# Kernel optimization log

Hardware: AMD Instinct MI355X
Metric: run time of the kernel (lower is better)

## Reference

```python
import jax
import jax.numpy as jnp
from jax import lax

D_MODEL = 1024
BATCH = 16
SEQ = 256
DEPTH = 4
DEC_BATCH = 4
DEC_SEQ = 1024
PAST_LEN = 256

GRID_W = 64
N_MIXERS = 3
N_MLA_LAYERS = (DEPTH + 2) // 3
N_GMLP_LAYERS = (DEPTH + 1) // 3
N_SWA_LAYERS = DEPTH // 3
ALPHA = (2.0 * DEPTH) ** 0.25
BETA = (8.0 * DEPTH) ** -0.25
MLA_HEADS = 8
MLA_Q_LORA = 384
MLA_KV_LORA = 256
MLA_NOPE = 128
MLA_ROPE = 64
MLA_V = 128
GM_FF = 6 * D_MODEL
GM_HALF = GM_FF // 2
GM_GROUPS = 8
CHUNK = 128
SWA_HEADS = 16
SWA_KV_HEADS = 4
SWA_HEAD_DIM = 64
WINDOW = 128
BAND = 128
N_EXPERTS = 16
EXPERT_FF = 2 * D_MODEL
EC_CAPACITY = 2
Q_BLOCK = 128
ROPE_BASE = 10000.0
NEG_INF = -1e30
EPS = 1e-6
F32 = jnp.float32


def rms_norm(x, gain):
    x32 = x.astype(F32)
    y = x32 * lax.rsqrt(jnp.mean(x32 * x32, axis=-1, keepdims=True) + EPS)
    return y.astype(x.dtype) * gain


def layer_norm(x, gain, bias=None):
    x32 = x.astype(F32)
    mu = jnp.mean(x32, axis=-1, keepdims=True)
    var = jnp.mean(jnp.square(x32 - mu), axis=-1, keepdims=True)
    y = ((x32 - mu) * lax.rsqrt(var + EPS)).astype(x.dtype) * gain
    return y if bias is None else y + bias


def modulation(cond, w, b):
    m = jax.nn.silu(cond) @ w + b
    return jnp.split(m[:, None, :], 6, axis=-1)


def axial_rope(x):
    L, d = x.shape[1], x.shape[-1]
    rows = L // GRID_W
    t_row = jnp.repeat(jnp.arange(rows), GRID_W).astype(F32)
    t_col = jnp.tile(jnp.arange(GRID_W), rows).astype(F32)
    n_freq = d // 4
    inv_freq = ROPE_BASE ** (-jnp.arange(n_freq, dtype=F32) / n_freq)

    def rot(xa, t):
        ang = t[:, None] * inv_freq[None, :]
        cos = jnp.cos(ang)[None, :, None, :]
        sin = jnp.sin(ang)[None, :, None, :]
        x1, x2 = jnp.split(xa, 2, axis=-1)
        return jnp.concatenate([x1 * cos - x2 * sin, x2 * cos + x1 * sin], axis=-1)

    xr, xc = jnp.split(x.astype(F32), 2, axis=-1)
    return jnp.concatenate([rot(xr, t_row), rot(xc, t_col)], axis=-1).astype(x.dtype)


def dense_attn(q, k, v, scale, sink=None):
    B, Lq, Hk, G, dk = q.shape
    nq = Lq // Q_BLOCK
    qb = jnp.moveaxis(q.reshape(B, nq, Q_BLOCK, Hk, G, dk), 1, 0)

    def one_block(qi):
        s = jnp.einsum('bqhgd,bkhd->bhgqk', qi, k).astype(F32) * scale
        if sink is not None:
            sk = jnp.broadcast_to(sink.astype(F32)[None, :, :, None, None], s.shape[:-1] + (1,))
            p = jax.nn.softmax(jnp.concatenate([s, sk], axis=-1), axis=-1)[..., :-1]
        else:
            p = jax.nn.softmax(s, axis=-1)
        return jnp.einsum('bhgqk,bkhd->bqhgd', p.astype(v.dtype), v)

    o = lax.map(one_block, qb)
    return jnp.moveaxis(o, 0, 1).reshape(B, Lq, Hk * G * v.shape[-1])


def window_attn(q, k, v, k_ctx, v_ctx, sink, scale):
    B, L, Hk, G, d = q.shape
    Lc = k_ctx.shape[1]
    nb = L // BAND
    qb = q.reshape(B, nb, BAND, Hk, G, d)

    def band(t):
        tp = jnp.pad(t, ((0, 0), (BAND, BAND), (0, 0), (0, 0))).reshape(B, nb + 2, BAND, Hk, t.shape[-1])
        return jnp.concatenate([tp[:, :-2], tp[:, 1:-1], tp[:, 2:]], axis=2)

    kb, vb = band(k), band(v)
    qi = jnp.arange(BAND)[:, None]
    kj = jnp.arange(3 * BAND)[None, :]
    rel = kj - BAND - qi
    kpos = jnp.arange(nb)[:, None, None] * BAND + kj[None] - BAND
    valid = (jnp.abs(rel) <= WINDOW)[None] & (kpos >= 0) & (kpos < L)

    s_loc = jnp.einsum('bnqhgd,bnkhd->bnhgqk', qb, kb).astype(F32) * scale
    s_loc = jnp.where(valid[None, :, None, None], s_loc, NEG_INF)
    s_ctx = jnp.einsum('bnqhgd,bchd->bnhgqc', qb, k_ctx).astype(F32) * scale
    s_sink = jnp.broadcast_to(sink.astype(F32)[None, None, :, :, None, None], s_loc.shape[:-1] + (1,))
    p = jax.nn.softmax(jnp.concatenate([s_loc, s_ctx, s_sink], axis=-1), axis=-1)
    p_loc = p[..., :3 * BAND].astype(v.dtype)
    p_ctx = p[..., 3 * BAND:3 * BAND + Lc].astype(v.dtype)
    o = (jnp.einsum('bnhgqk,bnkhd->bnqhgd', p_loc, vb)
         + jnp.einsum('bnhgqc,bchd->bnqhgd', p_ctx, v_ctx))
    return o.reshape(B, L, Hk * G * d)


def mla_project(h, w_in, q_gain, kv_gain, w_q_up):
    z = h @ w_in
    c_q, c_kv, k_pe = jnp.split(z, [MLA_Q_LORA, MLA_Q_LORA + MLA_KV_LORA], axis=-1)
    q = jnp.einsum('blr,rhd->blhd', rms_norm(c_q, q_gain), w_q_up)
    return q, rms_norm(c_kv, kv_gain), k_pe


def mla_keys_values(c_kv, k_pe, w_kv_up):
    kv = jnp.einsum('blr,rhd->blhd', c_kv, w_kv_up)
    k_nope, v = jnp.split(kv, [MLA_NOPE], axis=-1)
    k_rope = jnp.broadcast_to(k_pe[:, :, None, :], k_nope.shape[:3] + (MLA_ROPE,))
    return jnp.concatenate([k_nope, k_rope], axis=-1), v


def mla_context(h, w_in, q_gain, kv_gain, w_q_up, w_kv_up, w_out):
    q, c_kv, k_pe = mla_project(h, w_in, q_gain, kv_gain, w_q_up)
    k, v = mla_keys_values(c_kv, k_pe, w_kv_up)
    o = dense_attn(q[:, :, :, None, :], k, v, (MLA_NOPE + MLA_ROPE) ** -0.5)
    return o @ w_out, c_kv, k_pe


def mla_latent(h, ckv_ctx, kpe_ctx, w_in, q_gain, kv_gain, w_q_up, w_kv_up, w_out):
    q, c_kv, k_pe = mla_project(h, w_in, q_gain, kv_gain, w_q_up)
    q = jnp.concatenate([q[..., :MLA_NOPE], axial_rope(q[..., MLA_NOPE:])], axis=-1)
    k_pe = axial_rope(k_pe[:, :, None, :])[:, :, 0, :]
    k_lat, v_lat = mla_keys_values(c_kv, k_pe, w_kv_up)
    k_ctx, v_ctx = mla_keys_values(ckv_ctx, kpe_ctx, w_kv_up)
    k = jnp.concatenate([k_ctx, k_lat], axis=1)
    v = jnp.concatenate([v_ctx, v_lat], axis=1)
    o = dense_attn(q[:, :, :, None, :], k, v, (MLA_NOPE + MLA_ROPE) ** -0.5)
    return o @ w_out


def gmlp(h, w_in, v_gain, w_s, b_s, w_out):
    B, L, _ = h.shape
    z = jax.nn.gelu(h @ w_in)
    u, v = jnp.split(z, 2, axis=-1)
    v = layer_norm(v, v_gain)
    nc = L // CHUNK
    v = v.reshape(B, nc, CHUNK, GM_GROUPS, GM_HALF // GM_GROUPS)
    mixed = jnp.einsum('gnm,bkmgc->bkngc', w_s, v) + b_s.T[None, None, :, :, None]
    return (u * mixed.reshape(B, L, GM_HALF)) @ w_out


def swa_project(h, w_qkv):
    B, L, _ = h.shape
    qkv = h @ w_qkv
    q, k, v = jnp.split(qkv, [SWA_HEADS * SWA_HEAD_DIM, (SWA_HEADS + SWA_KV_HEADS) * SWA_HEAD_DIM], axis=-1)
    return (q.reshape(B, L, SWA_HEADS, SWA_HEAD_DIM),
            k.reshape(B, L, SWA_KV_HEADS, SWA_HEAD_DIM),
            v.reshape(B, L, SWA_KV_HEADS, SWA_HEAD_DIM))


def swa_context(h, w_qkv, sink, w_out):
    B, L, _ = h.shape
    q, k, v = swa_project(h, w_qkv)
    G = SWA_HEADS // SWA_KV_HEADS
    o = dense_attn(q.reshape(B, L, SWA_KV_HEADS, G, SWA_HEAD_DIM), k, v,
                   SWA_HEAD_DIM ** -0.5, sink.reshape(SWA_KV_HEADS, G))
    return o @ w_out, k, v


def swa_latent(h, k_ctx, v_ctx, w_qkv, sink, w_out):
    B, L, _ = h.shape
    q, k, v = swa_project(h, w_qkv)
    q, k = axial_rope(q), axial_rope(k)
    G = SWA_HEADS // SWA_KV_HEADS
    o = window_attn(q.reshape(B, L, SWA_KV_HEADS, G, SWA_HEAD_DIM), k, v, k_ctx, v_ctx,
                    sink.reshape(SWA_KV_HEADS, G), SWA_HEAD_DIM ** -0.5)
    return o @ w_out


def ec_moe(h, router, w_gate, w_up, w_down):
    x = h.reshape(-1, h.shape[-1])
    n_tok = x.shape[0]
    cap = EC_CAPACITY * n_tok // N_EXPERTS
    aff = jax.nn.softmax((x @ router).astype(F32), axis=-1)
    gate, idx = lax.top_k(aff.T, cap)
    xe = x[idx]
    hid = jax.nn.silu(jnp.einsum('ecd,edf->ecf', xe, w_gate)) * jnp.einsum('ecd,edf->ecf', xe, w_up)
    ye = jnp.einsum('ecf,efd->ecd', hid, w_down) * gate[..., None].astype(x.dtype)
    out = jnp.zeros_like(x).at[idx.reshape(-1)].add(ye.reshape(-1, x.shape[-1]))
    return out.reshape(h.shape)


def setup_inputs(seed: int = 0) -> dict:
    key = jax.random.key(seed)
    keys = jax.random.split(key, 40)
    counter = iter(range(40))

    def nrm(shape, scale=1.0):
        return jax.random.normal(keys[next(counter)], shape, F32) * scale

    d = D_MODEL
    return {
        'x_prompt': nrm((BATCH, SEQ, d)),
        'x_sample': nrm((DEC_BATCH, DEC_SEQ, d)),
        'cache_mla_ckv': nrm((DEC_BATCH, N_MLA_LAYERS, PAST_LEN, MLA_KV_LORA)),
        'cache_mla_kpe': nrm((DEC_BATCH, N_MLA_LAYERS, PAST_LEN, MLA_ROPE)),
        'cache_swa_k': nrm((DEC_BATCH, N_SWA_LAYERS, PAST_LEN, SWA_KV_HEADS, SWA_HEAD_DIM)),
        'cache_swa_v': nrm((DEC_BATCH, N_SWA_LAYERS, PAST_LEN, SWA_KV_HEADS, SWA_HEAD_DIM)),
        'c': nrm((DEC_BATCH, d)),
        'c_ctx': nrm((d,)),
        'mod_w': nrm((DEPTH, d, 6 * d), 0.5 * d ** -0.5),
        'mod_b': nrm((DEPTH, 6 * d), 0.02),
        'ln_gain': 1.0 + nrm((DEPTH, 2, d), 0.02),
        'ln_bias': nrm((DEPTH, 2, d), 0.02),
        'mla_w_in': nrm((N_MLA_LAYERS, d, MLA_Q_LORA + MLA_KV_LORA + MLA_ROPE), d ** -0.5),
        'mla_q_gain': 1.0 + nrm((N_MLA_LAYERS, MLA_Q_LORA), 0.02),
        'mla_kv_gain': 1.0 + nrm((N_MLA_LAYERS, MLA_KV_LORA), 0.02),
        'mla_w_q_up': nrm((N_MLA_LAYERS, MLA_Q_LORA, MLA_HEADS, MLA_NOPE + MLA_ROPE), MLA_Q_LORA ** -0.5),
        'mla_w_kv_up': nrm((N_MLA_LAYERS, MLA_KV_LORA, MLA_HEADS, MLA_NOPE + MLA_V), MLA_KV_LORA ** -0.5),
        'mla_w_out': nrm((N_MLA_LAYERS, MLA_HEADS * MLA_V, d), BETA * (MLA_HEADS * MLA_V) ** -0.5),
        'gm_w_in': nrm((N_GMLP_LAYERS, d, GM_FF), d ** -0.5),
        'gm_v_gain': 1.0 + nrm((N_GMLP_LAYERS, GM_HALF), 0.02),
        'gm_w_s': nrm((N_GMLP_LAYERS, GM_GROUPS, CHUNK, CHUNK), 0.5 * CHUNK ** -0.5),
        'gm_b_s': 1.0 + nrm((N_GMLP_LAYERS, GM_GROUPS, CHUNK), 0.1),
        'gm_w_out': nrm((N_GMLP_LAYERS, GM_HALF, d), BETA * GM_HALF ** -0.5),
        'swa_w_qkv': nrm((N_SWA_LAYERS, d, (SWA_HEADS + 2 * SWA_KV_HEADS) * SWA_HEAD_DIM), d ** -0.5),
        'swa_sink': nrm((N_SWA_LAYERS, SWA_HEADS), 0.5),
# ... rest of the reference not shown
```

## Files before the change

kernel.hip:

```cpp
#include <hip/hip_runtime.h>
#include <stdint.h>
#include <stdio.h>

#ifndef N_LAUNCH_PER_PHASE
#define N_LAUNCH_PER_PHASE 0
#endif

#define DEVI __device__ __forceinline__
#define LAS __attribute__((address_space(3)))
typedef unsigned short bf16_t;
typedef short bf16x8 __attribute__((ext_vector_type(8)));
typedef float f32x4 __attribute__((ext_vector_type(4)));
typedef float f32x2 __attribute__((ext_vector_type(2)));
typedef unsigned u32x4 __attribute__((ext_vector_type(4)));
typedef unsigned u32x2 __attribute__((ext_vector_type(2)));
typedef LAS unsigned char lds_t;

constexpr int D = 1024;
constexpr int NTOK = 8192, NPR = 4096;
constexpr int NROWS_KV = 9216;
constexpr int DEPTH = 4;
constexpr float ALPHA_F = 1.681792830507429f;
constexpr float EPS_F = 1e-6f;
constexpr float LOG2E = 1.4426950408889634f;
// ... 123 lines not shown
            const unsigned og = xb_add(&bar[XB_TOP], 1u);
            const unsigned tg = og / nx;
            if (og + 1u == (tg + 1u) * nx) xb_add(&bar[XB_TOPGEN], 1u);
            else XB_SPIN(xb_ld(&bar[XB_TOPGEN]) == tg, bar);
            __builtin_amdgcn_fence(__ATOMIC_ACQUIRE, "agent");
            xb_add(&bar[XB_XGEN(b.x)], 1u);
            asm volatile("s_waitcnt vmcnt(0)" ::: "memory");
        } else {
            XB_SPIN(xb_ld(&bar[XB_XGEN(b.x)]) == gen, bar);
            __builtin_amdgcn_fence(__ATOMIC_ACQUIRE, "agent");
            asm volatile("s_waitcnt vmcnt(0)" ::: "memory");
        }
    }
    __syncthreads();
}

typedef __bf16 bf16x2_t __attribute__((ext_vector_type(2)));
DEVI unsigned pk_bf16(float lo, float hi) {
    f32x2 f = {lo, hi}; bf16x2_t v = __builtin_convertvector(f, bf16x2_t); unsigned r; __builtin_memcpy(&r, &v, 4); return r; }
DEVI float bf_lo(unsigned w) { return __uint_as_float(w << 16); }
DEVI float bf_hi(unsigned w) { return __uint_as_float(w & 0xffff0000u); }
DEVI bf16x8 lds_ld128(lds_t* p) { return *(LAS bf16x8*)p; }
DEVI void lds_st128(lds_t* p, u32x4 v) { *(LAS u32x4*)p = v; }
DEVI float wave_sum(float v) {
#pragma unroll
    for (int o = 32; o >= 1; o >>= 1) v += __shfl_xor(v, o);
    return v;
}
DEVI float fexp2(float x) { return __builtin_amdgcn_exp2f(x); }
DEVI float frcp(float x) { return __builtin_amdgcn_rcpf(x); }
DEVI float silu_f(float x) { return x * frcp(1.0f + fexp2(-LOG2E * x)); }
DEVI float gelu_tanh_f(float x) {
    const float y = 0.7978845608028654f * (x + 0.044715f * x * x * x);
    const float e = fexp2((2.0f * LOG2E) * y);
    const float t = 1.0f - 2.0f * frcp(e + 1.0f);
    return 0.5f * x * (1.0f + t);
}
DEVI int cond_of_row(int row) { return row < NPR ? 0 : 1 + ((row - NPR) >> 10); }

struct Params {
    const float *x_prompt, *x_sample, *cache_ckv, *cache_kpe, *cache_k, *cache_v, *c, *c_ctx, *mod_w, *mod_b, *ln_gain, *ln_bias,
        *mla_w_in, *mla_q_gain, *mla_kv_gain, *mla_w_q_up, *mla_w_kv_up, *mla_w_out,
        *gm_w_in, *gm_v_gain, *gm_w_s, *gm_b_s, *gm_w_out, *swa_w_qkv, *swa_sink, *swa_w_out,
        *moe_router, *moe_w_gate, *moe_w_up, *moe_w_down;
    float* out;
    unsigned* bar;
// ... 288 lines not shown
        if (rem >= 2) asm volatile("s_waitcnt vmcnt(8)" ::: "memory");
        else if (rem == 1) asm volatile("s_waitcnt vmcnt(4)" ::: "memory");
        else asm volatile("s_waitcnt vmcnt(0)" ::: "memory");
        asm volatile("s_waitcnt lgkmcnt(0)" ::: "memory");
        __builtin_amdgcn_s_barrier();
        asm volatile("" ::: "memory");
        if (t + 3 < nk2) { lds_t* st = lds + ((t + 3) & 3) * STAGE; xd.issue(t + 3, st, tid); wd.issue(t + 3, st + XB, tid); }
        lds_t* cur = lds + (t & 3) * STAGE;
        gemm_compute32<BM, TRANS>(cur, cur + XB, acc, wr, wc, lane);
    }
    __syncthreads();
    { int t2 = tid; asm volatile("" : "+v"(t2));
      const int w2 = t2 >> 6; epi(acc, w2 >> 2, w2 & 3, t2 & 63); }
}

namespace pg8 {
constexpr int BM = 256, BK = 64, HALF = 128, HTB = HALF * BK * 2  , STAGE_BYTES = 8 * HTB;
DEVI int lds_byte(int r, int c) { const int st = (r >> 4) * 2 + (c >> 5), rr = r & 15, cc = c & 31, ob = rr * 64 + cc * 2; return st * 1024 + (ob ^ (((ob >> 9) & 1) << 5)); }
DEVI void stage_rc(int b, int& R, int& C) { const int st = b / 1024, sb = b % 1024, swz = sb ^ (((sb >> 9) & 1) << 5); R = (st >> 1) * 16 + swz / 64; C = (st & 1) * 32 + (swz % 64) / 2; }
DEVI int perm32(int rho) { const int n = rho >> 4, i = rho & 15; return 8 * (i >> 2) + 4 * n + (i & 3); }
struct Unit { int pm, pn, aux; };

template <class Epi, class Sched>
DEVI void gemm_phase(lds_t* lds, const int ldk  , const int nt  , const Sched& S, const Epi& E, const int tid) {
    const int wid = __builtin_amdgcn_readfirstlane(tid >> 6), lane = tid & 63, wr = wid >> 2, wc = wid & 3, fr = lane & 15, fq = lane >> 4;
    unsigned voffA[2], voffB[2];
#pragma unroll
    for (int i = 0; i < 2; ++i) { int R, C; stage_rc(tid * 16 + i * 8192, R, C); const int Rb = Epi::PERM ? ((R & ~31) + perm32(R & 31)) : R;
        voffA[i] = (unsigned)(R * ldk + C) * 2u; voffB[i] = (unsigned)(Rb * ldk + C) * 2u; }
    const size_t kstep = (size_t)(BK * 2);
    const size_t hstep = (size_t)HALF * ldk * 2;
    const unsigned ldsw = (unsigned)wid * 1024u;
    const int aoff = lds_byte(wr * 64 + fr, fq * 8), boff = lds_byte(wc * 32 + fr, fq * 8);
#define PG8_SA(b, h) (((b) * 2 + (h)) * HTB)
#define PG8_SB(b, h) ((4 + (b) * 2 + (h)) * HTB)
#define PG8_STAGE(bufoff, gbase, voff) do { _Pragma("unroll") for (int _i = 0; _i < 2; ++_i) \
        __builtin_amdgcn_global_load_lds((const unsigned*)((const char*)(gbase) + (voff)[_i]), (LAS unsigned*)(lds + (bufoff) + ldsw + _i * 8192), 16, 0, 0); } while (0)
#define PG8_LDA(dst, b, h) do { _Pragma("unroll") for (int m = 0; m < 4; ++m) _Pragma("unroll") for (int k = 0; k < 2; ++k) dst[m][k] = *(const LAS bf16x8*)(lds + PG8_SA(b, h) + aoff + m * 2048 + k * 1024); } while (0)
#define PG8_LDB(dst, b, h) do { _Pragma("unroll") for (int n = 0; n < 2; ++n) _Pragma("unroll") for (int k = 0; k < 2; ++k) dst[n][k] = *(const LAS bf16x8*)(lds + PG8_SB(b, h) + boff + n * 2048 + k * 1024); } while (0)
#define PG8_MMA(ai, bj, At, Bt) do { __builtin_amdgcn_s_setprio(1); _Pragma("unroll") for (int m = 0; m < 4; ++m) _Pragma("unroll") for (int n = 0; n < 2; ++n) _Pragma("unroll") for (int k = 0; k < 2; ++k) \
        acc[ai][bj][m][n] = __builtin_amdgcn_mfma_f32_16x16x32_bf16(Bt[n][k], At[m][k], acc[ai][bj][m][n], 0, 0, 0); __builtin_amdgcn_s_setprio(0); } while (0)
#define PG8_WAIT_V(n) asm volatile("s_waitcnt vmcnt(" #n ")" ::: "memory")
#define PG8_WAIT_L(n) asm volatile("s_waitcnt lgkmcnt(" #n ")" ::: "memory")
#define PG8_BAR __builtin_amdgcn_s_barrier()
#define PG8_SCHED __builtin_amdgcn_sched_barrier(0)
    Unit cur, nxt; int ui = 0;
    __syncthreads();
    if (!S.next(0, cur)) return;
    f32x4 acc[2][2][4][2];
#pragma unroll
    for (int a = 0; a < 2; ++a)
#pragma unroll
        for (int b = 0; b < 2; ++b)
#pragma unroll
            for (int m = 0; m < 4; ++m)
#pragma unroll
                for (int n = 0; n < 2; ++n) acc[a][b][m][n] = (f32x4){0.f, 0.f, 0.f, 0.f};
    bf16x8 At[4][2], B0[2][2], B1[2][2];
    const char* cA; const char* cB;
    S.ptrs(cur, cA, cB);
    PG8_STAGE(PG8_SB(0, 0), cB, voffB); PG8_STAGE(PG8_SA(0, 0), cA, voffA); PG8_STAGE(PG8_SB(0, 1), cB + hstep, voffB); PG8_STAGE(PG8_SA(0, 1), cA + hstep, voffA);
    if (wr == 1) PG8_BAR;
    PG8_WAIT_V(4); PG8_BAR;
    PG8_STAGE(PG8_SB(1, 0), cB + kstep, voffB); PG8_STAGE(PG8_SA(1, 0), cA + kstep, voffA); PG8_STAGE(PG8_SB(1, 1), cB + hstep + kstep, voffB);
    PG8_WAIT_V(6); PG8_BAR;
    for (;;) {
        const bool has_next = S.next(ui + 1, nxt);
        const char* nA = cA; const char* nB = cB;
        if (has_next) S.ptrs(nxt, nA, nB);
        for (int t = 0; t < nt; t += 2) {
            const bool last = (t == nt - 2);
            const char* a1 = cA + (size_t)(t + 1) * kstep;
            const char* a2 = last ? nA : cA + (size_t)(t + 2) * kstep; const char* b2 = last ? nB : cB + (size_t)(t + 2) * kstep;
            const char* a3 = a2 + kstep; const char* b3 = b2 + kstep;
            PG8_LDB(B0, 0, 0); PG8_SCHED; PG8_LDA(At, 0, 0); PG8_STAGE(PG8_SA(1, 1), a1 + hstep, voffA);
            PG8_WAIT_L(8); PG8_BAR; PG8_WAIT_L(0); PG8_MMA(0, 0, At, B0); PG8_BAR; PG8_SCHED;
            PG8_LDB(B1, 0, 1); PG8_STAGE(PG8_SB(0, 0), b2, voffB);
            PG8_BAR; PG8_WAIT_L(0); PG8_MMA(0, 1, At, B1); PG8_BAR;
            PG8_LDA(At, 0, 1); PG8_STAGE(PG8_SA(0, 0), a2, voffA);
            PG8_BAR; PG8_WAIT_L(0); PG8_MMA(1, 0, At, B0); PG8_BAR; PG8_SCHED;
            PG8_STAGE(PG8_SB(0, 1), b2 + hstep, voffB);
            PG8_WAIT_V(6); PG8_BAR; PG8_MMA(1, 1, At, B1); PG8_BAR;
            PG8_LDB(B0, 1, 0); PG8_SCHED; PG8_LDA(At, 1, 0); PG8_STAGE(PG8_SA(0, 1), a2 + hstep, voffA);
            PG8_WAIT_L(8); PG8_BAR; PG8_WAIT_L(0); PG8_MMA(0, 0, At, B0); PG8_BAR; PG8_SCHED;
            PG8_LDB(B1, 1, 1); PG8_STAGE(PG8_SB(1, 0), b3, voffB);
            PG8_BAR; PG8_WAIT_L(0); PG8_MMA(0, 1, At, B1); PG8_BAR;
            PG8_LDA(At, 1, 1); PG8_STAGE(PG8_SA(1, 0), a3, voffA);
            PG8_BAR; PG8_WAIT_L(0); PG8_MMA(1, 0, At, B0); PG8_BAR; PG8_SCHED;
            PG8_STAGE(PG8_SB(1, 1), b3 + hstep, voffB);
            PG8_WAIT_V(6); PG8_BAR; PG8_MMA(1, 1, At, B1); PG8_BAR;
        }
        E(acc, cur, wr, wc, fr, fq);
        if (!has_next) break;
#pragma unroll
        for (int a = 0; a < 2; ++a)
#pragma unroll
            for (int b = 0; b < 2; ++b)
#pragma unroll
                for (int m = 0; m < 4; ++m)
#pragma unroll
                    for (int n = 0; n < 2; ++n) acc[a][b][m][n] = (f32x4){0.f, 0.f, 0.f, 0.f};
        cur = nxt; cA = nA; cB = nB; ++ui;
    }
    PG8_WAIT_V(0);
    if (wr == 0) PG8_BAR;
    PG8_BAR;
#undef PG8_SA
#undef PG8_SB
#undef PG8_STAGE
#undef PG8_LDA
#undef PG8_LDB
#undef PG8_MMA
#undef PG8_WAIT_V
#undef PG8_WAIT_L
#undef PG8_BAR
// ... 144 lines not shown
            kp = (lane & 16) ? (kp * cs + other * sn) : (kp * cs - other * sn);
        }
        p.KPE[(size_t)row * 64 + lane] = (bf16_t)(pk_bf16(kp, 0.f) & 0xffffu);
    }
}

DEVI void phase_ln_a(const Params& p, int layer, lds_t* lds, int bid, int nblk, int tid) {
    const int lane = tid & 63, wave = tid >> 6;
    LAS float* rt = (LAS float*)lds;
    const float* router = p.moe_router + (size_t)layer * 1024 * 16;
    __syncthreads();
    for (int i = tid; i < 4096; i += NTHREADS) {
        const f32x4 w = *(const f32x4*)(router + i * 4);
        const int k = i >> 2, e0 = (i & 3) * 4;
        rt[(e0 + 0) * 1024 + k] = w[0]; rt[(e0 + 1) * 1024 + k] = w[1]; rt[(e0 + 2) * 1024 + k] = w[2]; rt[(e0 + 3) * 1024 + k] = w[3];
    }
    __syncthreads();
    const float* lg = p.ln_gain + (layer * 2 + 0) * 1024; const float* lb = p.ln_bias + (layer * 2 + 0) * 1024;
    for (int r0 = (bid * 8 + wave) * 4; r0 < NTOK; r0 += nblk * 32) {
        const int cnd = cond_of_row(r0);
        const float* sh = modp(p, layer, cnd, 3); const float* scl = modp(p, layer, cnd, 4);
        f32x4 v[4][4];
        float mu[4], rs[4];
#pragma unroll
        for (int j = 0; j < 4; ++j)
#pragma unroll
            for (int i = 0; i < 4; ++i) v[j][i] = *(const f32x4*)(p.T + (size_t)(r0 + j) * D + lane * 4 + 256 * i);
#pragma unroll
        for (int j = 0; j < 4; ++j) { float s = 0.f;
#pragma unroll
            for (int i = 0; i < 4; ++i) s += (v[j][i][0] + v[j][i][1]) + (v[j][i][2] + v[j][i][3]);
            mu[j] = s; }
#pragma unroll
        for (int j = 0; j < 4; ++j) mu[j] = wave_sum(mu[j]) * (1.0f / 1024.0f);
#pragma unroll
        for (int j = 0; j < 4; ++j) { float q = 0.f;
#pragma unroll
            for (int i = 0; i < 4; ++i) { v[j][i] = v[j][i] - mu[j]; q += (v[j][i][0] * v[j][i][0] + v[j][i][1] * v[j][i][1]) + (v[j][i][2] * v[j][i][2] + v[j][i][3] * v[j][i][3]); }
            rs[j] = q; }
#pragma unroll
        for (int j = 0; j < 4; ++j) rs[j] = rsqrtf(wave_sum(rs[j]) * (1.0f / 1024.0f) + EPS_F);
        float lgt[4][16];
#pragma unroll
        for (int j = 0; j < 4; ++j)
#pragma unroll
            for (int e = 0; e < 16; ++e) lgt[j][e] = 0.f;
#pragma unroll
        for (int i = 0; i < 4; ++i) {
            const int col = lane * 4 + 256 * i;
            const f32x4 g4 = *(const f32x4*)(lg + col), b4 = *(const f32x4*)(lb + col), sc4 = *(const f32x4*)(scl + col) + 1.0f, sh4 = *(const f32x4*)(sh + col);
// ... 222 lines not shown
        __builtin_amdgcn_sched_barrier(0);
    }
}

template <int BM> struct EpiZ { float* Z; int m0, n0;
    DEVI void operator()(const f32x4 (&acc)[BM / 32][4], int wr, int wc, int lane) const {
        const int r16 = lane & 15, g = lane >> 4;
#pragma unroll
        for (int mb = 0; mb < BM / 32; ++mb) { const int row = m0 + wr * (BM / 2) + mb * 16 + r16;
#pragma unroll
            for (int nb = 0; nb < 4; ++nb) { const int col = n0 + wc * 64 + nb * 16 + 4 * g; if (col < 704) *(f32x4*)(Z + (size_t)row * 704 + col) = acc[mb][nb]; } }
    } };
DEVI void phase_mla_win(const Params& p, int j, lds_t* lds, int bid, int nblk, int tid) {
    constexpr int MT = NTOK / GBM, NU = MT * 3;
    for (int u = xcd_first_unit(bid, nblk); u < NU; u += nblk) {
        const int mt = u % MT, nt = u / MT;
        RowLin rf{p.H + (size_t)mt * GBM * 1024, 1024u};
        RowClamp wf{p.WTI + (size_t)j * 704 * 1024, 1024u, nt * 256, 703};
        EpiZ<GBM> epi{p.Z, mt * GBM, nt * 256};
        gemm_unit_bb3<GBM, true>(lds, rf, wf, 16, epi, tid);
    }
}

template <int BM> struct EpiQ { bf16_t* Q; int m0, n0; float scale;
    DEVI void operator()(f32x4 (&acc)[BM / 32][4], int wr, int wc, int lane) const {
        const int r16 = lane & 15, g = lane >> 4;
        const int ncol0 = n0 + wc * 64;
        if (m0 >= NPR && (ncol0 % 192) == 128) rope_tile<BM / 32>(acc, m0 + wr * (BM / 2), lane);
#pragma unroll
        for (int mb = 0; mb < BM / 32; ++mb) { const int row = m0 + wr * (BM / 2) + mb * 16 + r16;
#pragma unroll
            for (int nb = 0; nb < 4; ++nb) st_bf16x4(Q + (size_t)row * 1536 + ncol0 + nb * 16 + 4 * g, acc[mb][nb] * scale); }
    } };
template <int BM> struct EpiKN { bf16_t* KN; int m0, n0;
    DEVI void operator()(const f32x4 (&acc)[BM / 32][4], int wr, int wc, int lane) const {
        const int r16 = lane & 15, g = lane >> 4;
#pragma unroll
        for (int mb = 0; mb < BM / 32; ++mb) { const int row = m0 + wr * (BM / 2) + mb * 16 + r16;
#pragma unroll
            for (int nb = 0; nb < 4; ++nb) st_bf16x4(KN + (size_t)row * 1024 + n0 + wc * 64 + nb * 16 + 4 * g, acc[mb][nb]); }
    } };
template <int BM> struct EpiVT { bf16_t* VTP; bf16_t* VTS; int m0, n0;
    DEVI void operator()(const f32x4 (&acc)[BM / 32][4], int wr, int wc, int lane) const {
        const int r16 = lane & 15, g = lane >> 4;
#pragma unroll
        for (int mb = 0; mb < BM / 32; ++mb) { const int row = m0 + wr * (BM / 2) + mb * 16 + 4 * g;
            bf16_t* dst;
            if (row < NPR) dst = VTP + (size_t)(row >> 8) * (8 * 128 * 256) + (row & 255);
            else if (row < NTOK) dst = VTS + (size_t)((row - NPR) >> 10) * (8 * 128 * 1280) + 256 + ((row - NPR) & 1023);
            else dst = VTS + (size_t)((row - NTOK) >> 8) * (8 * 128 * 1280) + ((row - NTOK) & 255);
            const size_t ldk = row < NPR ? 256 : 1280;
#pragma unroll
            for (int nb = 0; nb < 4; ++nb) { const int col = n0 + wc * 64 + nb * 16 + r16;
                st_bf16x4(dst + (size_t)col * ldk, acc[mb][nb]); } }
    } };
DEVI void phase_mla_up(const Params& p, int j, lds_t* lds, int bid, int nblk, int tid) {
    const float qscale = 0.07216878364870322f * LOG2E;
    constexpr int MTQ = NTOK / GBM2, MTK = NROWS_KV / GBM2, NQ = MTQ * 6, NK = MTK * 4, NU = NQ + 2 * NK;
    for (int u = xcd_first_unit(bid, nblk); u < NU; u += nblk) {
        if (u < NQ) {
            const int mt = u % MTQ, nt = u / MTQ;
            RowLin rf{p.CQ + (size_t)mt * GBM2 * 384, 384u};
            RowLin wf{p.WTQ + (size_t)j * 1536 * 384 + (size_t)nt * 256 * 384, 384u};
            EpiQ<GBM2> epi{p.Q, mt * GBM2, nt * 256, qscale};
            gemm_unit_bb<GBM2, true>(lds, rf, wf, 6, epi, tid);
        } else if (u < NQ + NK) {
            const int v = u - NQ, mt = v % MTK, nt = v / MTK;
            RowLin rf{p.CKV + (size_t)mt * GBM2 * 256, 256u};
            RowKv wf{p.WTKV + (size_t)j * 2048 * 256, nt * 256, 0};
            EpiKN<GBM2> epi{p.KN, mt * GBM2, nt * 256};
            gemm_unit_bb<GBM2, true>(lds, rf, wf, 4, epi, tid);
        } else {
            const int v = u - NQ - NK, mt = v % MTK, nt = v / MTK;
            RowLin rf{p.CKV + (size_t)mt * GBM2 * 256, 256u};
            RowKv wf{p.WTKV + (size_t)j * 2048 * 256, nt * 256, 1};
            EpiVT<GBM2> epi{p.VTP, p.VTS, mt * GBM2, nt * 256};
            gemm_unit_bb<GBM2, false>(lds, rf, wf, 4, epi, tid);
        }
    }
}

struct EpiRes { float* T; const float* X0; const float* mod; int layer, m0, n0;
    DEVI void operator()(const f32x4 (&acc)[4][4], int wr, int wc, int lane) const {
        const int r16 = lane & 15, g = lane >> 4;
        const int cnd = cond_of_row(m0);
        const float* gt = mod + ((size_t)(layer * 5 + cnd) * 6 + 2) * 1024;
#pragma unroll
        for (int nb = 0; nb < 4; ++nb) { const int col = n0 + wc * 64 + nb * 16 + 4 * g; const f32x4 gv = *(const f32x4*)(gt + col);
#pragma unroll
            for (int mb = 0; mb < 4; ++mb) { const size_t o = (size_t)(m0 + wr * 64 + mb * 16 + r16) * 1024 + col;
                *(f32x4*)(T + o) = *(const f32x4*)(X0 + o) * ALPHA_F + gv * acc[mb][nb]; } }
    } };
DEVI void phase_out_proj(const Params& p, int layer, const bf16_t* A, int K, const bf16_t* Wt, lds_t* lds, int bid, int nblk, int tid) {
    constexpr int NU = 64 * 4;
    for (int u = xcd_first_unit(bid, nblk); u < NU; u += nblk) {
        const int mt = u & 63, nt = u >> 6;
        RowLin rf{A + (size_t)mt * 128 * K, (unsigned)K};
        RowLin wf{Wt + (size_t)nt * 256 * K, (unsigned)K};
        const float* xres = layer ? p.X0 : (mt * 128 < NPR ? p.x_prompt : p.x_sample - (size_t)NPR * D);
        EpiRes epi{p.T, xres, p.mod, layer, mt * 128, nt * 256};
        gemm_unit_bb3<128, true>(lds, rf, wf, K / 64, epi, tid);
    }
}

struct SchedGmWin { const bf16_t* H; const bf16_t* W; int v0, G;
    DEVI bool next(int i, pg8::Unit& u) const {
        const int L = i * G + v0; if (L >= 768) return false;
        if (L < 384) { const int g = L >> 5, w = L & 31; u.pm = (g & 3) * 8 + (w & 7); u.pn = (g >> 2) * 4 + (w >> 3); u.aux = 0; }
        else { const int g = (L - 384) >> 5, w = L & 31; u.pm = (g % 3) * 4 + (w & 3); u.pn = (g / 3) * 8 + (w >> 2); u.aux = 1; }
        return true; }
    DEVI void ptrs(const pg8::Unit& u, const char*& a, const char*& b) const {
        if (u.aux == 0) { a = (const char*)(H + (size_t)u.pm * 256 * 1024); b = (const char*)(W + (size_t)u.pn * 256 * 1024); }
        else { a = (const char*)(W + (size_t)(3072 + u.pm * 256) * 1024); b = (const char*)(H + (size_t)u.pn * 256 * 1024); } }
};
struct EpiGmWin { static constexpr bool PERM = true; bf16_t* U; bf16_t* GVT; float* GST;
    DEVI void operator()(const f32x4 (&acc)[2][2][4][2], const pg8::Unit& u, int wr, int wc, int fr_in, int fq_in) const {
        int ln = fr_in | (fq_in << 4); asm volatile("" : "+v"(ln));
        const int fr = ln & 15, fq = ln >> 4;
        const bool vhalf = u.aux != 0;
#pragma unroll
        for (int bj = 0; bj < 2; ++bj) {
            f32x4 s0 = (f32x4){0.f, 0.f, 0.f, 0.f}, s1 = s0, q0 = s0, q1 = s0;
            const int cpos = u.pn * 256 + bj * 128 + wc * 32 + 8 * fq;
#pragma unroll
            for (int ai = 0; ai < 2; ++ai)
// ... 379 lines not shown
        }
    }
}

constexpr int N_PHASES = 2 + 10 * DEPTH;
__global__ void __launch_bounds__(NTHREADS, 2) fwd_kernel(Params p_kernarg) {
    extern __shared__ __attribute__((aligned(16))) unsigned char smem[];
    lds_t* lds = (lds_t*)smem;
    const int tid0 = threadIdx.x, bid0 = blockIdx.x, nblk0 = gridDim.x;
    const int wave0 = __builtin_amdgcn_readfirstlane(tid0 >> 6);
    volatile LAS unsigned* misc = (volatile LAS unsigned*)(lds + LDS_MAIN);
    if (tid0 == 0) { misc[0] = 0u; misc[1] = 0u; misc[2] = 0u; misc[3] = 0u; }
    __syncthreads();
    typedef const __attribute__((address_space(4))) Params* kparams_t;
    kparams_t pp = (kparams_t)__builtin_amdgcn_kernarg_segment_ptr();
    const int lo = (int)pp->ph_lo, hi = (int)pp->ph_hi;
    XcdBarrier bar; bar.bar = pp->bar; bar.x = 0; bar.st = misc;
    if (hi - lo > 1) bar = xcd_barrier_post(bar.bar, misc);
#define IN(k) (lo <= (k) && (k) < hi)
#ifndef REP_MASK
#define REP_MASK 0
#endif
#define RUN(k, knext, cls, body) do { if (IN(k)) { { asm volatile("" : "+s"(pp)); Params p; __builtin_memcpy(&p, pp, sizeof(Params)); \
        int tid = wave0 * 64 + (int)__builtin_amdgcn_mbcnt_hi(~0u, __builtin_amdgcn_mbcnt_lo(~0u, 0u)), bid = bid0, nblk = nblk0; asm volatile("" : "+v"(tid)); asm volatile("" : "+s"(bid), "+s"(nblk)); body; \
        if ((REP_MASK) & (cls)) { asm volatile("" : "+v"(tid)); body; } } if (IN(knext)) { xcd_barrier(bar); if ((REP_MASK) & 8192) xcd_barrier(bar); } } } while (0)
    RUN(0, 1, 64, { phase_modulation(p, lds, bid, nblk, tid); phase_wconv(p, lds, bid, nblk, tid); });
    RUN(1, 2, 512, phase_prep(p, bid, nblk, tid));
#pragma unroll 1
    for (int li = 0; li < DEPTH; ++li) {
        const int kind = li % 3, j = li / 3, base = 2 + 10 * li;
        if (kind == 0) {
            RUN(base + 0, base + 1, 32, phase_mla_win(p, j, lds, bid, nblk, tid));
            RUN(base + 1, base + 2, 1024, phase_mla_norm(p, j, bid, nblk, tid));
            RUN(base + 2, base + 3, 32, phase_mla_up(p, j, lds, bid, nblk, tid));
            RUN(base + 3, base + 4, 16, phase_mla_attn(p, lds, bid, nblk, tid));
            RUN(base + 4, base + 5, 8, phase_out_proj(p, li, p.O, 1024, p.WTO + (size_t)j * 1024 * 1024, lds, bid, nblk, tid));
        } else if (kind == 1) {
            RUN(base + 0, base + 1, 4, phase_gm_win(p, lds, bid, nblk, tid));
            RUN(base + 1, base + 2, 128, phase_gm_spatial(p, lds, bid, nblk, tid));
            RUN(base + 2, base + 5, 8, phase_out_proj(p, li, p.TT, 3072, p.WTGO, lds, bid, nblk, tid));
        } else {
            RUN(base + 0, base + 1, 32, phase_swa_qkv(p, lds, bid, nblk, tid));
            RUN(base + 1, base + 2, 16, phase_swa_attn(p, lds, bid, nblk, tid));
            RUN(base + 2, base + 5, 8, phase_out_proj(p, li, p.O, 1024, p.WTSO, lds, bid, nblk, tid));
        }
        RUN(base + 5, base + 6, 2048, phase_ln_a(p, li, lds, bid, nblk, tid));
        RUN(base + 6, base + 7, 256, phase_topk(p, lds, bid, nblk, tid));
// ... 105 lines not shown
```

Measured before the change: 2.207 ms.

## Port MLA up-projection and output projection to the 256x256 pipelined GEMM

Replaces the older per-unit GEMM routines in the MLA up-projection (Q, K, V) and in the output projection with the 8-wave 256x256 pg8 pipelined GEMM, using new grid schedulers and epilogues. The output projection now splits K into two halves written as separate bf16 partials, and the residual (ALPHA*x plus the two partials) moves into the following LayerNorm phase. The GEMM gains separate half-row strides for A and B so that the 128/256-row K and V tiles fit, and lane ids are recomputed to keep register pressure down. The aim is larger tiles with more data reuse and deeper pipelining. The cost is extra bf16 partial traffic and a rounding change in the residual path.

New measurement: 2.160 ms. -2.1%, faster.

```diff
diff --git a/kernel.hip b/kernel.hip
--- a/kernel.hip
+++ b/kernel.hip
@@ -169,6 +169,7 @@
 DEVI float bf_hi(unsigned w) { return __uint_as_float(w & 0xffff0000u); }
 DEVI bf16x8 lds_ld128(lds_t* p) { return *(LAS bf16x8*)p; }
 DEVI void lds_st128(lds_t* p, u32x4 v) { *(LAS u32x4*)p = v; }
+DEVI int lane_id_fresh() { unsigned z = 0u; asm volatile("" : "+s"(z)); return (int)__builtin_amdgcn_mbcnt_hi(~0u, __builtin_amdgcn_mbcnt_lo(~0u, z)); }
 DEVI float wave_sum(float v) {
 #pragma unroll
     for (int o = 32; o >= 1; o >>= 1) v += __shfl_xor(v, o);
@@ -503,14 +504,15 @@
 struct Unit { int pm, pn, aux; };
 
 template <class Epi, class Sched>
-DEVI void gemm_phase(lds_t* lds, const int ldk  , const int nt  , const Sched& S, const Epi& E, const int tid) {
+DEVI void gemm_phase(lds_t* lds, const int ldk  , const int nt  , const Sched& S, const Epi& E, const int tid,
+                      const int hrowsA = HALF, const int hrowsB = HALF  ) {
     const int wid = __builtin_amdgcn_readfirstlane(tid >> 6), lane = tid & 63, wr = wid >> 2, wc = wid & 3, fr = lane & 15, fq = lane >> 4;
     unsigned voffA[2], voffB[2];
 #pragma unroll
     for (int i = 0; i < 2; ++i) { int R, C; stage_rc(tid * 16 + i * 8192, R, C); const int Rb = Epi::PERM ? ((R & ~31) + perm32(R & 31)) : R;
         voffA[i] = (unsigned)(R * ldk + C) * 2u; voffB[i] = (unsigned)(Rb * ldk + C) * 2u; }
     const size_t kstep = (size_t)(BK * 2);
-    const size_t hstep = (size_t)HALF * ldk * 2;
+    const size_t hstepA = (size_t)hrowsA * ldk * 2, hstepB = (size_t)hrowsB * ldk * 2;
     const unsigned ldsw = (unsigned)wid * 1024u;
     const int aoff = lds_byte(wr * 64 + fr, fq * 8), boff = lds_byte(wc * 32 + fr, fq * 8);
 #define PG8_SA(b, h) (((b) * 2 + (h)) * HTB)
@@ -540,10 +542,10 @@
     bf16x8 At[4][2], B0[2][2], B1[2][2];
     const char* cA; const char* cB;
     S.ptrs(cur, cA, cB);
-    PG8_STAGE(PG8_SB(0, 0), cB, voffB); PG8_STAGE(PG8_SA(0, 0), cA, voffA); PG8_STAGE(PG8_SB(0, 1), cB + hstep, voffB); PG8_STAGE(PG8_SA(0, 1), cA + hstep, voffA);
+    PG8_STAGE(PG8_SB(0, 0), cB, voffB); PG8_STAGE(PG8_SA(0, 0), cA, voffA); PG8_STAGE(PG8_SB(0, 1), cB + hstepB, voffB); PG8_STAGE(PG8_SA(0, 1), cA + hstepA, voffA);
     if (wr == 1) PG8_BAR;
     PG8_WAIT_V(4); PG8_BAR;
-    PG8_STAGE(PG8_SB(1, 0), cB + kstep, voffB); PG8_STAGE(PG8_SA(1, 0), cA + kstep, voffA); PG8_STAGE(PG8_SB(1, 1), cB + hstep + kstep, voffB);
+    PG8_STAGE(PG8_SB(1, 0), cB + kstep, voffB); PG8_STAGE(PG8_SA(1, 0), cA + kstep, voffA); PG8_STAGE(PG8_SB(1, 1), cB + hstepB + kstep, voffB);
     PG8_WAIT_V(6); PG8_BAR;
     for (;;) {
         const bool has_next = S.next(ui + 1, nxt);
@@ -554,24 +556,24 @@
             const char* a1 = cA + (size_t)(t + 1) * kstep;
             const char* a2 = last ? nA : cA + (size_t)(t + 2) * kstep; const char* b2 = last ? nB : cB + (size_t)(t + 2) * kstep;
             const char* a3 = a2 + kstep; const char* b3 = b2 + kstep;
-            PG8_LDB(B0, 0, 0); PG8_SCHED; PG8_LDA(At, 0, 0); PG8_STAGE(PG8_SA(1, 1), a1 + hstep, voffA);
+            PG8_LDB(B0, 0, 0); PG8_SCHED; PG8_LDA(At, 0, 0); PG8_STAGE(PG8_SA(1, 1), a1 + hstepA, voffA);
             PG8_WAIT_L(8); PG8_BAR; PG8_WAIT_L(0); PG8_MMA(0, 0, At, B0); PG8_BAR; PG8_SCHED;
             PG8_LDB(B1, 0, 1); PG8_STAGE(PG8_SB(0, 0), b2, voffB);
             PG8_BAR; PG8_WAIT_L(0); PG8_MMA(0, 1, At, B1); PG8_BAR;
             PG8_LDA(At, 0, 1); PG8_STAGE(PG8_SA(0, 0), a2, voffA);
             PG8_BAR; PG8_WAIT_L(0); PG8_MMA(1, 0, At, B0); PG8_BAR; PG8_SCHED;
-            PG8_STAGE(PG8_SB(0, 1), b2 + hstep, voffB);
+            PG8_STAGE(PG8_SB(0, 1), b2 + hstepB, voffB);
             PG8_WAIT_V(6); PG8_BAR; PG8_MMA(1, 1, At, B1); PG8_BAR;
-            PG8_LDB(B0, 1, 0); PG8_SCHED; PG8_LDA(At, 1, 0); PG8_STAGE(PG8_SA(0, 1), a2 + hstep, voffA);
+            PG8_LDB(B0, 1, 0); PG8_SCHED; PG8_LDA(At, 1, 0); PG8_STAGE(PG8_SA(0, 1), a2 + hstepA, voffA);
             PG8_WAIT_L(8); PG8_BAR; PG8_WAIT_L(0); PG8_MMA(0, 0, At, B0); PG8_BAR; PG8_SCHED;
             PG8_LDB(B1, 1, 1); PG8_STAGE(PG8_SB(1, 0), b3, voffB);
             PG8_BAR; PG8_WAIT_L(0); PG8_MMA(0, 1, At, B1); PG8_BAR;
             PG8_LDA(At, 1, 1); PG8_STAGE(PG8_SA(1, 0), a3, voffA);
             PG8_BAR; PG8_WAIT_L(0); PG8_MMA(1, 0, At, B0); PG8_BAR; PG8_SCHED;
-            PG8_STAGE(PG8_SB(1, 1), b3 + hstep, voffB);
+            PG8_STAGE(PG8_SB(1, 1), b3 + hstepB, voffB);
             PG8_WAIT_V(6); PG8_BAR; PG8_MMA(1, 1, At, B1); PG8_BAR;
         }
-        E(acc, cur, wr, wc, fr, fq);
+        { const int ln = lane_id_fresh(); E(acc, cur, wr, wc, ln & 15, ln >> 4); }
         if (!has_next) break;
 #pragma unroll
         for (int a = 0; a < 2; ++a)
@@ -762,10 +764,17 @@
         const float* sh = modp(p, layer, cnd, 3); const float* scl = modp(p, layer, cnd, 4);
         f32x4 v[4][4];
         float mu[4], rs[4];
+        const float* xres = layer ? p.X0 : (r0 < NPR ? p.x_prompt : p.x_sample - (size_t)NPR * D);
+        const bf16_t* Y0 = (const bf16_t*)p.T; const bf16_t* Y1 = Y0 + (size_t)NTOK * D;
 #pragma unroll
         for (int j = 0; j < 4; ++j)
 #pragma unroll
-            for (int i = 0; i < 4; ++i) v[j][i] = *(const f32x4*)(p.T + (size_t)(r0 + j) * D + lane * 4 + 256 * i);
+            for (int i = 0; i < 4; ++i) {
+                const size_t o = (size_t)(r0 + j) * D + lane * 4 + 256 * i;
+                const u32x2 ya = *(const u32x2*)(Y0 + o), yb = *(const u32x2*)(Y1 + o);
+                f32x4 yv; yv[0] = bf_lo(ya.x) + bf_lo(yb.x); yv[1] = bf_hi(ya.x) + bf_hi(yb.x); yv[2] = bf_lo(ya.y) + bf_lo(yb.y); yv[3] = bf_hi(ya.y) + bf_hi(yb.y);
+                v[j][i] = *(const f32x4*)(xres + o) * ALPHA_F + yv;
+            }
 #pragma unroll
         for (int j = 0; j < 4; ++j) { float s = 0.f;
 #pragma unroll
@@ -1034,85 +1043,122 @@
     }
 }
 
-template <int BM> struct EpiQ { bf16_t* Q; int m0, n0; float scale;
-    DEVI void operator()(f32x4 (&acc)[BM / 32][4], int wr, int wc, int lane) const {
-        const int r16 = lane & 15, g = lane >> 4;
-        const int ncol0 = n0 + wc * 64;
-        if (m0 >= NPR && (ncol0 % 192) == 128) rope_tile<BM / 32>(acc, m0 + wr * (BM / 2), lane);
-#pragma unroll
-        for (int mb = 0; mb < BM / 32; ++mb) { const int row = m0 + wr * (BM / 2) + mb * 16 + r16;
-#pragma unroll
-            for (int nb = 0; nb < 4; ++nb) st_bf16x4(Q + (size_t)row * 1536 + ncol0 + nb * 16 + 4 * g, acc[mb][nb] * scale); }
+template <int NPM, int NPN, int GM, int GN>
+struct SchedGrid { const bf16_t* A; const bf16_t* B; int v0, G; size_t tileA, tileB;
+    static_assert(NPM % GM == 0 && NPN % GN == 0, "unit grid");
+    DEVI bool next(int i, pg8::Unit& u) const {
+        const int L = __builtin_amdgcn_readfirstlane(i * G + v0); if (L >= NPM * NPN) return false;
+        constexpr int NGM = NPM / GM;
+        const int g = L / (GM * GN), w = L % (GM * GN); u.pm = (g % NGM) * GM + (w % GM); u.pn = (g / NGM) * GN + (w / GM); u.aux = 0; return true; }
+    DEVI void ptrs(const pg8::Unit& u, const char*& a, const char*& b) const { a = (const char*)(A + (size_t)u.pm * tileA); b = (const char*)(B + (size_t)u.pn * tileB); }
+};
+DEVI int rot_unit(int v, int off, int G) { int r = v - off; if (r < 0) r += G; return r; }
+struct EpiMlaQ { static constexpr bool PERM = false; bf16_t* Q; float scale;
+    DEVI void operator()(const f32x4 (&acc)[2][2][4][2], const pg8::Unit& u, int wr, int wc, int fr_in, int fq_in) const {
+        int ln = fr_in | (fq_in << 4); asm volatile("" : "+v"(ln));
+#pragma unroll
+        for (int bj = 0; bj < 2; ++bj) {
+            const int c0 = u.pn * 256 + bj * 128 + wc * 32;
+            const int gi = (c0 % 192) >> 5;
+            const bool rope = (u.pm >= 16) && (gi >= 4);
+#pragma unroll
+            for (int ai = 0; ai < 2; ++ai)
+#pragma unroll
+                for (int m = 0; m < 4; ++m) { asm volatile("" : "+v"(ln)); const int fr = ln & 15, fq = ln >> 4;
+                    const int row = u.pm * 256 + ai * 128 + wr * 64 + m * 16 + fr;
+                    f32x4 x1 = acc[ai][bj][m][0], x2 = acc[ai][bj][m][1];
+                    if (rope) { const int t = (row - NPR) & 1023, pos = (gi == 4) ? (t >> 6) : (t & 63);
+#pragma unroll
+                        for (int j = 0; j < 4; ++j) { const f32x2 cs = *(const f32x2*)(rope_tab + (pos * 16 + 4 * fq + j) * 2);
+                            const float a = x1[j], b = x2[j]; x1[j] = a * cs.x - b * cs.y; x2[j] = b * cs.x + a * cs.y; } }
+                    bf16_t* dst = Q + (size_t)row * 1536 + c0 + 4 * fq;
+                    st_bf16x4(dst, x1 * scale); st_bf16x4(dst + 16, x2 * scale);
+                    __builtin_amdgcn_sched_barrier(0); }
+        }
     } };
-template <int BM> struct EpiKN { bf16_t* KN; int m0, n0;
-    DEVI void operator()(const f32x4 (&acc)[BM / 32][4], int wr, int wc, int lane) const {
-        const int r16 = lane & 15, g = lane >> 4;
-#pragma unroll
-        for (int mb = 0; mb < BM / 32; ++mb) { const int row = m0 + wr * (BM / 2) + mb * 16 + r16;
-#pragma unroll
-            for (int nb = 0; nb < 4; ++nb) st_bf16x4(KN + (size_t)row * 1024 + n0 + wc * 64 + nb * 16 + 4 * g, acc[mb][nb]); }
+struct EpiMlaK { static constexpr bool PERM = true; bf16_t* KN;
+    DEVI void operator()(const f32x4 (&acc)[2][2][4][2], const pg8::Unit& u, int wr, int wc, int fr_in, int fq_in) const {
+        int ln = fr_in | (fq_in << 4); asm volatile("" : "+v"(ln));
+        const int fr = ln & 15, fq = ln >> 4;
+#pragma unroll
+        for (int ai = 0; ai < 2; ++ai)
+#pragma unroll
+            for (int m = 0; m < 4; ++m) { const int row = u.pm * 256 + ai * 128 + wr * 64 + m * 16 + fr;
+#pragma unroll
+                for (int bj = 0; bj < 2; ++bj) { const f32x4 a = acc[ai][bj][m][0], b = acc[ai][bj][m][1];
+                    u32x4 w; w.x = pk_bf16(a[0], a[1]); w.y = pk_bf16(a[2], a[3]); w.z = pk_bf16(b[0], b[1]); w.w = pk_bf16(b[2], b[3]);
+                    *(u32x4*)(KN + (size_t)row * 1024 + u.pn * 256 + bj * 128 + wc * 32 + 8 * fq) = w; } }
     } };
-template <int BM> struct EpiVT { bf16_t* VTP; bf16_t* VTS; int m0, n0;
-    DEVI void operator()(const f32x4 (&acc)[BM / 32][4], int wr, int wc, int lane) const {
-        const int r16 = lane & 15, g = lane >> 4;
-#pragma unroll
-        for (int mb = 0; mb < BM / 32; ++mb) { const int row = m0 + wr * (BM / 2) + mb * 16 + 4 * g;
-            bf16_t* dst;
-            if (row < NPR) dst = VTP + (size_t)(row >> 8) * (8 * 128 * 256) + (row & 255);
-            else if (row < NTOK) dst = VTS + (size_t)((row - NPR) >> 10) * (8 * 128 * 1280) + 256 + ((row - NPR) & 1023);
-            else dst = VTS + (size_t)((row - NTOK) >> 8) * (8 * 128 * 1280) + ((row - NTOK) & 255);
-            const size_t ldk = row < NPR ? 256 : 1280;
-#pragma unroll
-            for (int nb = 0; nb < 4; ++nb) { const int col = n0 + wc * 64 + nb * 16 + r16;
-                st_bf16x4(dst + (size_t)col * ldk, acc[mb][nb]); } }
+struct EpiMlaV { static constexpr bool PERM = true; bf16_t* VTP; bf16_t* VTS;
+    DEVI void operator()(const f32x4 (&acc)[2][2][4][2], const pg8::Unit& u, int wr, int wc, int fr_in, int fq_in) const {
+        int ln = fr_in | (fq_in << 4); asm volatile("" : "+v"(ln));
+        const int fr = ln & 15, fq = ln >> 4;
+        const int R0 = u.pn * 256;
+        bf16_t* base; unsigned ldk;
+        if (R0 < NPR) { base = VTP + (size_t)(R0 >> 8) * (8 * 128 * 256); ldk = 256; }
+        else if (R0 < NTOK) { base = VTS + (size_t)((R0 - NPR) >> 10) * (8 * 128 * 1280) + 256 + ((R0 - NPR) & 1023); ldk = 1280; }
+        else { base = VTS + (size_t)((R0 - NTOK) >> 8) * (8 * 128 * 1280); ldk = 1280; }
+#pragma unroll
+        for (int ai = 0; ai < 2; ++ai)
+#pragma unroll
+            for (int m = 0; m < 4; ++m) { const unsigned hd = (unsigned)((2 * u.pm + ai) * 128 + wr * 64 + m * 16 + fr);
+#pragma unroll
+                for (int bj = 0; bj < 2; ++bj) { const f32x4 a = acc[ai][bj][m][0], b = acc[ai][bj][m][1];
+                    u32x4 w; w.x = pk_bf16(a[0], a[1]); w.y = pk_bf16(a[2], a[3]); w.z = pk_bf16(b[0], b[1]); w.w = pk_bf16(b[2], b[3]);
+                    *(u32x4*)(base + (unsigned)(hd * ldk + bj * 128 + wc * 32 + 8 * fq)) = w; }
+                __builtin_amdgcn_sched_barrier(0); }
     } };
 DEVI void phase_mla_up(const Params& p, int j, lds_t* lds, int bid, int nblk, int tid) {
-    const float qscale = 0.07216878364870322f * LOG2E;
-    constexpr int MTQ = NTOK / GBM2, MTK = NROWS_KV / GBM2, NQ = MTQ * 6, NK = MTK * 4, NU = NQ + 2 * NK;
-    for (int u = xcd_first_unit(bid, nblk); u < NU; u += nblk) {
-        if (u < NQ) {
-            const int mt = u % MTQ, nt = u / MTQ;
-            RowLin rf{p.CQ + (size_t)mt * GBM2 * 384, 384u};
-            RowLin wf{p.WTQ + (size_t)j * 1536 * 384 + (size_t)nt * 256 * 384, 384u};
-            EpiQ<GBM2> epi{p.Q, mt * GBM2, nt * 256, qscale};
-            gemm_unit_bb<GBM2, true>(lds, rf, wf, 6, epi, tid);
-        } else if (u < NQ + NK) {
-            const int v = u - NQ, mt = v % MTK, nt = v / MTK;
-            RowLin rf{p.CKV + (size_t)mt * GBM2 * 256, 256u};
-            RowKv wf{p.WTKV + (size_t)j * 2048 * 256, nt * 256, 0};
-            EpiKN<GBM2> epi{p.KN, mt * GBM2, nt * 256};
-            gemm_unit_bb<GBM2, true>(lds, rf, wf, 4, epi, tid);
-        } else {
-            const int v = u - NQ - NK, mt = v % MTK, nt = v / MTK;
-            RowLin rf{p.CKV + (size_t)mt * GBM2 * 256, 256u};
-            RowKv wf{p.WTKV + (size_t)j * 2048 * 256, nt * 256, 1};
-            EpiVT<GBM2> epi{p.VTP, p.VTS, mt * GBM2, nt * 256};
-            gemm_unit_bb<GBM2, false>(lds, rf, wf, 4, epi, tid);
-        }
-    }
-}
-
-struct EpiRes { float* T; const float* X0; const float* mod; int layer, m0, n0;
-    DEVI void operator()(const f32x4 (&acc)[4][4], int wr, int wc, int lane) const {
-        const int r16 = lane & 15, g = lane >> 4;
-        const int cnd = cond_of_row(m0);
-        const float* gt = mod + ((size_t)(layer * 5 + cnd) * 6 + 2) * 1024;
-#pragma unroll
-        for (int nb = 0; nb < 4; ++nb) { const int col = n0 + wc * 64 + nb * 16 + 4 * g; const f32x4 gv = *(const f32x4*)(gt + col);
-#pragma unroll
-            for (int mb = 0; mb < 4; ++mb) { const size_t o = (size_t)(m0 + wr * 64 + mb * 16 + r16) * 1024 + col;
-                *(f32x4*)(T + o) = *(const f32x4*)(X0 + o) * ALPHA_F + gv * acc[mb][nb]; } }
+    int v = xcd_first_unit(bid, nblk);
+    const int wid = __builtin_amdgcn_readfirstlane(tid >> 6);
+    const bf16_t* wkv = p.WTKV + (size_t)j * 2048 * 256;
+    {
+        SchedGrid<32, 6, 16, 2> S{p.CQ, p.WTQ + (size_t)j * 1536 * 384, v, nblk, (size_t)256 * 384, (size_t)256 * 384};
+        EpiMlaQ E{p.Q, 0.07216878364870322f * LOG2E};
+        pg8::gemm_phase(lds, 384, 6, S, E, tid);
+    }
+    tid = wid * 64 + lane_id_fresh(); asm volatile("" : "+s"(v)); __builtin_amdgcn_sched_barrier(0);
+    {
+        SchedGrid<36, 4, 4, 4> S{p.CKV, wkv, rot_unit(v, 192 % nblk, nblk), nblk, (size_t)256 * 256, (size_t)512 * 256};
+        EpiMlaK E{p.KN};
+        pg8::gemm_phase(lds, 256, 4, S, E, tid, 128, 256);
+    }
+    tid = wid * 64 + lane_id_fresh(); asm volatile("" : "+s"(v)); __builtin_amdgcn_sched_barrier(0);
+    {
+        SchedGrid<4, 36, 4, 4> S{wkv + (size_t)128 * 256, p.CKV, rot_unit(v, 80 % nblk, nblk), nblk, (size_t)512 * 256, (size_t)256 * 256};
+        EpiMlaV E{p.VTP, p.VTS};
+        pg8::gemm_phase(lds, 256, 4, S, E, tid, 256, 128);
+    }
+}
+
+struct SchedOut { const bf16_t* A; const bf16_t* W; int K, v0, G;
+    DEVI bool next(int i, pg8::Unit& u) const {
+        const int L = i * G + v0; if (L >= 256) return false;
+        const int g = L >> 5, w = L & 31; u.aux = g & 1; u.pm = (g >> 1) * 8 + (w & 7); u.pn = w >> 3; return true; }
+    DEVI void ptrs(const pg8::Unit& u, const char*& a, const char*& b) const {
+        a = (const char*)(A + (size_t)u.pm * 256 * K + (size_t)u.aux * (K >> 1)); b = (const char*)(W + (size_t)u.pn * 256 * K + (size_t)u.aux * (K >> 1)); }
+};
+struct EpiOut { static constexpr bool PERM = true; bf16_t* Y; const float* mod; int layer;
+    DEVI void operator()(const f32x4 (&acc)[2][2][4][2], const pg8::Unit& u, int wr, int wc, int fr_in, int fq_in) const {
+        int ln = fr_in | (fq_in << 4); asm volatile("" : "+v"(ln));
+        const int fr = ln & 15, fq = ln >> 4;
+        const float* gt = mod + ((size_t)(layer * 5 + cond_of_row(u.pm * 256)) * 6 + 2) * 1024;
+        bf16_t* Yk = Y + (size_t)u.aux * NTOK * D;
+#pragma unroll
+        for (int bj = 0; bj < 2; ++bj) { const int col = u.pn * 256 + bj * 128 + wc * 32 + 8 * fq;
+            const f32x4 g0 = *(const f32x4*)(gt + col), g1 = *(const f32x4*)(gt + col + 4);
+#pragma unroll
+            for (int ai = 0; ai < 2; ++ai)
+#pragma unroll
+                for (int m = 0; m < 4; ++m) { const int row = u.pm * 256 + ai * 128 + wr * 64 + m * 16 + fr;
+                    const f32x4 a = acc[ai][bj][m][0] * g0, b = acc[ai][bj][m][1] * g1;
+                    u32x4 w; w.x = pk_bf16(a[0], a[1]); w.y = pk_bf16(a[2], a[3]); w.z = pk_bf16(b[0], b[1]); w.w = pk_bf16(b[2], b[3]);
+                    *(u32x4*)(Yk + (size_t)row * D + col) = w; } }
     } };
 DEVI void phase_out_proj(const Params& p, int layer, const bf16_t* A, int K, const bf16_t* Wt, lds_t* lds, int bid, int nblk, int tid) {
-    constexpr int NU = 64 * 4;
-    for (int u = xcd_first_unit(bid, nblk); u < NU; u += nblk) {
-        const int mt = u & 63, nt = u >> 6;
-        RowLin rf{A + (size_t)mt * 128 * K, (unsigned)K};
-        RowLin wf{Wt + (size_t)nt * 256 * K, (unsigned)K};
-        const float* xres = layer ? p.X0 : (mt * 128 < NPR ? p.x_prompt : p.x_sample - (size_t)NPR * D);
-        EpiRes epi{p.T, xres, p.mod, layer, mt * 128, nt * 256};
-        gemm_unit_bb3<128, true>(lds, rf, wf, K / 64, epi, tid);
-    }
+    SchedOut S{A, Wt, K, xcd_first_unit(bid, nblk), nblk};
+    EpiOut E{(bf16_t*)p.T, p.mod, layer};
+    pg8::gemm_phase(lds, K, K >> 7, S, E, tid);
 }
 
 struct SchedGmWin { const bf16_t* H; const bf16_t* W; int v0, G;
@@ -1538,7 +1584,7 @@
 #define REP_MASK 0
 #endif
 #define RUN(k, knext, cls, body) do { if (IN(k)) { { asm volatile("" : "+s"(pp)); Params p; __builtin_memcpy(&p, pp, sizeof(Params)); \
-        int tid = wave0 * 64 + (int)__builtin_amdgcn_mbcnt_hi(~0u, __builtin_amdgcn_mbcnt_lo(~0u, 0u)), bid = bid0, nblk = nblk0; asm volatile("" : "+v"(tid)); asm volatile("" : "+s"(bid), "+s"(nblk)); body; \
+        unsigned zz = 0u; asm volatile("" : "+s"(zz)); int tid = wave0 * 64 + (int)__builtin_amdgcn_mbcnt_hi(~0u, __builtin_amdgcn_mbcnt_lo(~0u, zz)), bid = bid0, nblk = nblk0; asm volatile("" : "+v"(tid)); asm volatile("" : "+s"(bid), "+s"(nblk)); body; \
         if ((REP_MASK) & (cls)) { asm volatile("" : "+v"(tid)); body; } } if (IN(knext)) { xcd_barrier(bar); if ((REP_MASK) & 8192) xcd_barrier(bar); } } } while (0)
     RUN(0, 1, 64, { phase_modulation(p, lds, bid, nblk, tid); phase_wconv(p, lds, bid, nblk, tid); });
     RUN(1, 2, 512, phase_prep(p, bid, nblk, tid));
```
